# Performance work log

Hardware: AMD Instinct MI355X
Metric: run time of the kernel (lower is better)

Reference implementation:

```python
"""Hybrid bidirectional encoder layer: macaron SwiGLU pair around a gated parallel token-mixing sub-layer
(dilated sliding-window attention mixture + FNet Fourier mixing + memory cross-attention), sandwich RMSNorm,
shared T5 relative-position bias table.

Inputs: x_prompt (BATCH, SEQ, D_MODEL), x_sample (DEC_BATCH, DEC_SEQ, D_MODEL),
        mem_prompt (BATCH, MEM_TOKENS, D_MODEL), mem_sample (DEC_BATCH, MEM_TOKENS, D_MODEL), weights.
Outputs: (y_prompt (BATCH, SEQ, D_MODEL), y_sample (DEC_BATCH, DEC_SEQ, D_MODEL)).
"""
import math
import jax, jax.numpy as jnp
from jax import lax

D_MODEL = 2048
BATCH = 16
SEQ = 2048
DEPTH = 1
DEC_BATCH = 4
DEC_SEQ = 4096

DILATED_GROUPS = ((128, 1), (512, 4), (2048, 16))
N_DIL_GROUPS = 3
GROUP_HEADS = 4
ATTN_HEAD_DIM = 128
ATTN_HEADS = N_DIL_GROUPS * GROUP_HEADS
ATTN_WIDTH = ATTN_HEADS * ATTN_HEAD_DIM
ATTN_OUT = GROUP_HEADS * ATTN_HEAD_DIM
FNET_GROUPS = 4
FNET_GROUP_DIM = 256
FNET_WIDTH = FNET_GROUPS * FNET_GROUP_DIM
MEM_TOKENS = 256
MEM_HEADS = 4
MEM_HEAD_DIM = 256
MEM_WIDTH = MEM_HEADS * MEM_HEAD_DIM
IN_WIDTH = 3 * ATTN_WIDTH + FNET_WIDTH + MEM_WIDTH
N_BRANCHES = 3
D_FF = 5632
N_BUCKETS = 32
MAX_EXACT = 8
REL_MAX_DIST = 1024
RMS_EPS = 1e-6
NEG_INF = -1e30


def _rms(x, g):
    xf = x.astype(jnp.float32)
    y = xf * lax.rsqrt(jnp.mean(xf * xf, axis=-1, keepdims=True) + RMS_EPS)
    return (y * g.astype(jnp.float32)).astype(x.dtype)


def _swiglu(h, w_in, w_out):
    a, b = jnp.split(h @ w_in, 2, axis=-1)
    return (jax.nn.silu(a) * b) @ w_out


def _t5_bucket(rel):
    half = N_BUCKETS // 2
    n = jnp.abs(rel)
    nf = jnp.maximum(n, 1).astype(jnp.float32)
    large = MAX_EXACT + (jnp.log(nf / MAX_EXACT) / math.log(REL_MAX_DIST / MAX_EXACT)
                         * (half - MAX_EXACT)).astype(jnp.int32)
    large = jnp.minimum(large, half - 1)
    return jnp.where(rel > 0, half, 0) + jnp.where(n < MAX_EXACT, n, large)


def _dilated_group(q, k, v, window, dil, bias_table):
    B, S, H, E = q.shape
    L = S // dil
    R = window // (2 * dil)
    nblk = -(-L // R)
    Lp = nblk * R

    def sub(t):
        return t.reshape(B, L, dil, H, E).transpose(0, 2, 1, 3, 4)

    qs = jnp.pad(sub(q), ((0, 0), (0, 0), (0, Lp - L), (0, 0), (0, 0))).reshape(B, dil, nblk, R, H, E)

    def key_blocks(t):
        tp = jnp.pad(sub(t), ((0, 0), (0, 0), (R, Lp - L + R), (0, 0), (0, 0)))
        tp = tp.reshape(B, dil, nblk + 2, R, H, E)
        return jnp.concatenate([tp[:, :, :-2], tp[:, :, 1:-1], tp[:, :, 2:]], axis=3)

    kb = key_blocks(k)
    vb = key_blocks(v)
    s_idx = jnp.arange(R)[:, None]
    t_idx = jnp.arange(3 * R)[None, :]
    delta = t_idx - R - s_idx
    bias = bias_table[_t5_bucket(delta * dil)].transpose(2, 0, 1).astype(jnp.float32)
    key_sub = jnp.arange(nblk)[:, None, None] * R - R + t_idx[None]
    valid = (jnp.abs(delta) <= R)[None] & (key_sub >= 0) & (key_sub < L)

    logits = jnp.einsum('bdnqhe,bdnkhe->bdnhqk', qs, kb).astype(jnp.float32) * (E ** -0.5) + bias
    logits = jnp.where(valid[:, None], logits, NEG_INF)
    m = jnp.max(logits, axis=-1, keepdims=True)
    p = jnp.exp(logits - m)
    den = jnp.sum(p, axis=-1, keepdims=True)
    o = jnp.einsum('bdnhqk,bdnkhe->bdnqhe', p / den, vb.astype(jnp.float32))
    lse = (m + jnp.log(den))[..., 0]
    o = o.reshape(B, dil, Lp, H, E)[:, :, :L].transpose(0, 2, 1, 3, 4).reshape(B, S, H, E)
    lse = lse.transpose(0, 1, 2, 4, 3).reshape(B, dil, Lp, H)[:, :, :L].transpose(0, 2, 1, 3).reshape(B, S, H)
    return o, lse


def _dilated_mixture(q, k, v, rel_bias):
    B, S = q.shape[:2]
    outs, lses = [], []
    for g, (window, dil) in enumerate(DILATED_GROUPS):
        o, lse = _dilated_group(q[:, :, g], k[:, :, g], v[:, :, g], window, dil,
                                rel_bias[:, g * GROUP_HEADS:(g + 1) * GROUP_HEADS])
        outs.append(o)
        lses.append(lse)
    alpha = jax.nn.softmax(jnp.stack(lses, axis=0), axis=0)
    o = jnp.sum(alpha[..., None] * jnp.stack(outs, axis=0), axis=0)
    return o.reshape(B, S, ATTN_OUT).astype(q.dtype)


def _fourier(u):
    B, S, _ = u.shape
    ug = u.reshape(B, S, FNET_GROUPS, FNET_GROUP_DIM).astype(jnp.float32)
    f = jnp.fft.fft2(ug, axes=(1, 3), norm="ortho").real
    return f.reshape(B, S, FNET_WIDTH).astype(u.dtype)


def _memory(q_m, mem, mem_norm, w_mem_kv):
    B, S, _ = q_m.shape
    M = mem.shape[1]
    kv = (_rms(mem, mem_norm) @ w_mem_kv).reshape(B, M, 2, MEM_HEADS, MEM_HEAD_DIM)
    q = q_m.reshape(B, S, MEM_HEADS, MEM_HEAD_DIM)
    logits = jnp.einsum('bshe,bmhe->bhsm', q, kv[:, :, 0]).astype(jnp.float32) * (MEM_HEAD_DIM ** -0.5)
    p = jax.nn.softmax(logits, axis=-1)
    o = jnp.einsum('bhsm,bmhe->bshe', p, kv[:, :, 1].astype(jnp.float32))
    return o.reshape(B, S, MEM_WIDTH).astype(q_m.dtype)


def _layer(x, mem, rel_bias, f1_pre, f1_wi, f1_wo, f1_post, mix_pre, mem_norm, w_in, w_mem_kv,
           w_gate, b_gate, w_pa, w_pf, w_pm, w_out, mix_post, f2_pre, f2_wi, f2_wo, f2_post):
    B, S, D = x.shape
    x = x + 0.5 * _rms(_swiglu(_rms(x, f1_pre), f1_wi, f1_wo), f1_post)
    h = _rms(x, mix_pre)
    z = h @ w_in
    qkv_a = z[..., :3 * ATTN_WIDTH].reshape(B, S, 3, N_DIL_GROUPS, GROUP_HEADS, ATTN_HEAD_DIM)
    u_f = z[..., 3 * ATTN_WIDTH:3 * ATTN_WIDTH + FNET_WIDTH]
    q_m = z[..., 3 * ATTN_WIDTH + FNET_WIDTH:]
    a = _dilated_mixture(qkv_a[:, :, 0], qkv_a[:, :, 1], qkv_a[:, :, 2], rel_bias)
    f = _fourier(u_f)
    m = _memory(q_m, mem, mem_norm, w_mem_kv)
    gates = jax.nn.sigmoid((h @ w_gate + b_gate).astype(jnp.float32)).astype(x.dtype).reshape(B, S, N_BRANCHES, D)
    merged = gates[:, :, 0] * (a @ w_pa) + gates[:, :, 1] * (f @ w_pf) + gates[:, :, 2] * (m @ w_pm)
    x = x + _rms(merged @ w_out, mix_post)
    x = x + 0.5 * _rms(_swiglu(_rms(x, f2_pre), f2_wi, f2_wo), f2_post)
    return x


def setup_inputs(seed: int = 0) -> dict:
    key = jax.random.key(seed)
    ks = jax.random.split(key, 32)
    f32 = jnp.float32

    def w(k, shape, fan_in):
        return jax.random.normal(k, shape, f32) * (fan_in ** -0.5)

    def gain(k):
        return 1.0 + 0.01 * jax.random.normal(k, (DEPTH, D_MODEL), f32)

    return {
        "x_prompt": jax.random.normal(ks[0], (BATCH, SEQ, D_MODEL), f32),
        "x_sample": jax.random.normal(ks[1], (DEC_BATCH, DEC_SEQ, D_MODEL), f32),
        "mem_prompt": jax.random.normal(ks[2], (BATCH, MEM_TOKENS, D_MODEL), f32),
        "mem_sample": jax.random.normal(ks[3], (DEC_BATCH, MEM_TOKENS, D_MODEL), f32),
        "rel_bias": 0.1 * jax.random.normal(ks[4], (N_BUCKETS, ATTN_HEADS), f32),
        "ffn1_norm_pre": gain(ks[5]),
        "ffn1_w_in": w(ks[6], (DEPTH, D_MODEL, 2 * D_FF), D_MODEL),
        "ffn1_w_out": w(ks[7], (DEPTH, D_FF, D_MODEL), D_FF),
        "ffn1_norm_post": gain(ks[8]),
        "mix_norm_pre": gain(ks[9]),
        "mem_norm": gain(ks[10]),
        "w_in": w(ks[11], (DEPTH, D_MODEL, IN_WIDTH), D_MODEL),
        "w_mem_kv": w(ks[12], (DEPTH, D_MODEL, 2 * MEM_WIDTH), D_MODEL),
        "w_gate": w(ks[13], (DEPTH, D_MODEL, N_BRANCHES * D_MODEL), D_MODEL),
        "b_gate": 0.01 * jax.random.normal(ks[14], (DEPTH, N_BRANCHES * D_MODEL), f32),
        "w_proj_attn": w(ks[15], (DEPTH, ATTN_OUT, D_MODEL), ATTN_OUT),
        "w_proj_fnet": w(ks[16], (DEPTH, FNET_WIDTH, D_MODEL), FNET_WIDTH),
        "w_proj_mem": w(ks[17], (DEPTH, MEM_WIDTH, D_MODEL), MEM_WIDTH),
        "w_out": w(ks[18], (DEPTH, D_MODEL, D_MODEL), D_MODEL),
        "mix_norm_post": gain(ks[19]),
        "ffn2_norm_pre": gain(ks[20]),
        "ffn2_w_in": w(ks[21], (DEPTH, D_MODEL, 2 * D_FF), D_MODEL),
        "ffn2_w_out": w(ks[22], (DEPTH, D_FF, D_MODEL), D_FF),
        "ffn2_norm_post": gain(ks[23]),
    }


def reference(x_prompt, x_sample, mem_prompt, mem_sample, rel_bias,
              ffn1_norm_pre, ffn1_w_in, ffn1_w_out, ffn1_norm_post,
              mix_norm_pre, mem_norm, w_in, w_mem_kv, w_gate, b_gate,
              w_proj_attn, w_proj_fnet, w_proj_mem, w_out, mix_norm_post,
              ffn2_norm_pre, ffn2_w_in, ffn2_w_out, ffn2_norm_post):
    y_prompt = x_prompt
    y_sample = x_sample
    for l in range(DEPTH):
        lw = (ffn1_norm_pre[l], ffn1_w_in[l], ffn1_w_out[l], ffn1_norm_post[l],
              mix_norm_pre[l], mem_norm[l], w_in[l], w_mem_kv[l], w_gate[l], b_gate[l],
              w_proj_attn[l], w_proj_fnet[l], w_proj_mem[l], w_out[l], mix_norm_post[l],
              ffn2_norm_pre[l], ffn2_w_in[l], ffn2_w_out[l], ffn2_norm_post[l])
        y_prompt = _layer(y_prompt, mem_prompt, rel_bias, *lw)
        y_sample = _layer(y_sample, mem_sample, rel_bias, *lw)
    return (y_prompt, y_sample)
```

## Files before the change

### kernel.hip

```cpp
#include <hip/hip_runtime.h>
#include <hip/hip_cooperative_groups.h>
#include <cstdio>
#include <cstdint>
namespace cg = cooperative_groups;

#ifndef MK_COOP
#define MK_COOP 1
#endif

#define LAS __attribute__((address_space(3)))
typedef unsigned short bf16_t;
typedef short bf16x8 __attribute__((ext_vector_type(8)));
typedef float f32x4 __attribute__((ext_vector_type(4)));
typedef float f32x16 __attribute__((ext_vector_type(16)));
typedef unsigned u32x4 __attribute__((ext_vector_type(4)));
typedef unsigned u32x2 __attribute__((ext_vector_type(2)));

constexpr int TT = 49152, DM = 2048, DFF = 5632, NIN = 6656, NGT = 6144, CH = 16384, NAFM = 2560;
constexpr int TP = 32768;
constexpr float RMS_EPS = 1e-6f;
constexpr float LOG2E = 1.4426950408889634f;
constexpr size_t MiB = 1u << 20;
constexpr size_t WS_W1U = 1 * MiB;
constexpr size_t WS_W1D = WS_W1U + 44 * MiB;
constexpr size_t WS_YT = WS_W1D + 22 * MiB;
constexpr size_t WS_WIN = WS_YT + 66 * MiB;
constexpr size_t WS_WG = WS_WIN + 26 * MiB;
constexpr size_t WS_WKV = WS_WG + 24 * MiB;
constexpr size_t WS_WP = WS_WKV + 8 * MiB;
constexpr size_t WS_WO = WS_WP + 10 * MiB;
constexpr size_t WS_XN = WS_WO + 8 * MiB;
constexpr size_t WS_H = WS_XN + 192 * MiB;
constexpr size_t WS_ZG = WS_H;
constexpr size_t WS_GG = WS_ZG + 208 * MiB;
constexpr size_t WS_AFM = WS_GG + 192 * MiB;
constexpr size_t WS_LSE = WS_AFM + 80 * MiB;
constexpr size_t WS_MEMN = WS_LSE + 1 * MiB;
constexpr size_t WS_KV = WS_MEMN + 20 * MiB;
constexpr size_t WS_HEND = WS_H + 528 * MiB;
static_assert(WS_KV + 20 * MiB <= WS_HEND, "overlay map");
constexpr size_t WS_DS2 = WS_HEND;
constexpr size_t WS_DS4 = WS_DS2 + 16 * MiB;
constexpr size_t WS_D256 = WS_DS4 + 64 * MiB;
constexpr size_t WS_END = WS_D256 + 1 * MiB;
static_assert(WS_END <= 1024 * MiB, "workspace");

constexpr int LDS_BYTES = 140288;

__device__ __forceinline__ unsigned cvt_pk_bf16(float lo, float hi) { unsigned r; asm volatile("v_cvt_pk_bf16_f32 %0, %1, %2" : "=v"(r) : "v"(lo), "v"(hi)); return r; }
__device__ __forceinline__ float bf_lo(unsigned u) { return __uint_as_float(u << 16); }
__device__ __forceinline__ float bf_hi(unsigned u) { return __uint_as_float(u & 0xffff0000u); }
__device__ __forceinline__ float wave_sum(float v) {
#pragma unroll
    for (int o = 1; o < 64; o <<= 1) v += __shfl_xor(v, o);
    return v;
}
__device__ __forceinline__ float sigmoidf_(float x) { return __builtin_amdgcn_rcpf(1.0f + __builtin_amdgcn_exp2f(-x * LOG2E)); }

namespace pg8 {
constexpr int BM = 256, BK = 64, HALF = 128, HTB = HALF * BK * 2, STAGE_BYTES = 8 * HTB, NXCD = 8, WGM = 4;
__host__ __device__ __forceinline__ int lds_byte(int r, int c) { const int st = (r >> 4) * 2 + (c >> 5), rr = r & 15, cc = c & 31, ob = rr * 64 + cc * 2; return st * 1024 + (ob ^ (((ob >> 9) & 1) << 5)); }
__host__ __device__ __forceinline__ void stage_rc(int b, int& R, int& C) { const int st = b / 1024, sb = b % 1024, swz = sb ^ (((sb >> 9) & 1) << 5); R = (st >> 1) * 16 + swz / 64; C = (st & 1) * 32 + (swz % 64) / 2; }
__host__ __device__ __forceinline__ int perm32(int rho) { const int n = rho >> 4, i = rho & 15; return 8 * (i >> 2) + 4 * n + (i & 3); }

struct Unit { const char* A; const char* B; bf16_t* C; const bf16_t* C2; int nt; int aux; };
struct PN { int pm, pn; };
struct StaticOrder {
    int nM, nN, nwg, G, c;
    __device__ void init(int M, int N, int G_, int c_) { nM = M / BM; nN = N / BM; nwg = nM * nN; G = G_; c = c_; }
    __device__ bool next(int i, PN& u) const {
        const long L = (long)i * G + c; if (L >= nwg) return false;
        int wgid = (int)L; { const int q = nwg / NXCD, r = nwg % NXCD, xcd = wgid % NXCD, off = wgid / NXCD; wgid = (xcd < r ? xcd * (q + 1) : r * (q + 1) + (xcd - r) * q) + off; }
        const int nig = WGM * nN, gid = wgid / nig, fm = gid * WGM, gsz = (nM - fm) < WGM ? (nM - fm) : WGM;
        u.pm = fm + ((wgid % nig) % gsz); u.pn = (wgid % nig) / gsz; return true;
    }
};

// ... 8 lines not shown
#pragma unroll
                for (int n = 0; n < 2; ++n) bv[bj][n] = *(const f32x4*)(bias + u.aux + bj * HALF + wc * 32 + 8 * fq + 4 * n);
        }
#pragma unroll
        for (int ai = 0; ai < 2; ++ai)
#pragma unroll
            for (int m = 0; m < 4; ++m) { bf16_t* rowp = base + (size_t)(ai * HALF + m * 16) * ldc;
#pragma unroll
                for (int bj = 0; bj < 2; ++bj) { f32x4 v0 = acc[ai][bj][m][0], v1 = acc[ai][bj][m][1];
                    if (ACT == 1) { v0 = v0 + bv[bj][0]; v1 = v1 + bv[bj][1];
#pragma unroll
                        for (int e = 0; e < 4; ++e) { v0[e] = sigmoidf_(v0[e]); v1[e] = sigmoidf_(v1[e]); } }
                    u32x4 w; w.x = cvt_pk_bf16(v0[0], v0[1]); w.y = cvt_pk_bf16(v0[2], v0[3]); w.z = cvt_pk_bf16(v1[0], v1[1]); w.w = cvt_pk_bf16(v1[2], v1[3]);
                    *(u32x4*)(rowp + bj * HALF) = w; } }
    }
};
struct EpiSwiGLU {
    int ldc;
    __device__ __forceinline__ void operator()(const f32x4 (&acc)[2][2][4][2], const Unit& u, int wr, int wc, int fr, int fq) const {
        bf16_t* base = u.C + (size_t)(wr * 64 + fr) * ldc + wc * 32 + 8 * fq;
#pragma unroll
        for (int ai = 0; ai < 2; ++ai)
#pragma unroll
            for (int m = 0; m < 4; ++m) { bf16_t* rowp = base + (size_t)(ai * HALF + m * 16) * ldc;
                f32x4 v0, v1;
#pragma unroll
                for (int e = 0; e < 4; ++e) { const float a0 = acc[ai][0][m][0][e], a1 = acc[ai][0][m][1][e];
                    v0[e] = a0 * sigmoidf_(a0) * acc[ai][1][m][0][e]; v1[e] = a1 * sigmoidf_(a1) * acc[ai][1][m][1][e]; }
                u32x4 w; w.x = cvt_pk_bf16(v0[0], v0[1]); w.y = cvt_pk_bf16(v0[2], v0[3]); w.z = cvt_pk_bf16(v1[0], v1[1]); w.w = cvt_pk_bf16(v1[2], v1[3]);
                *(u32x4*)rowp = w; }
    }
};
struct EpiGateRMW {
    int ldc; const float* bias;
    __device__ __forceinline__ void operator()(const f32x4 (&acc)[2][2][4][2], const Unit& u, int wr, int wc, int fr, int fq) const {
        const size_t off0 = (size_t)(wr * 64 + fr) * ldc + wc * 32 + 8 * fq;
        f32x4 bv[2][2];
#pragma unroll
        for (int bj = 0; bj < 2; ++bj)
#pragma unroll
            for (int n = 0; n < 2; ++n) bv[bj][n] = *(const f32x4*)(bias + (u.aux >> 2) + bj * HALF + wc * 32 + 8 * fq + 4 * n);
#pragma unroll
        for (int ai = 0; ai < 2; ++ai)
#pragma unroll
            for (int m = 0; m < 4; ++m) { const size_t ro = off0 + (size_t)(ai * HALF + m * 16) * ldc;
#pragma unroll
                for (int bj = 0; bj < 2; ++bj) {
                    const u32x4 g = *(const u32x4*)(u.C2 + ro + bj * HALF);
                    u32x4 o = (u32x4){0u, 0u, 0u, 0u}; if (u.aux & 3) o = *(const u32x4*)(u.C + ro + bj * HALF);
                    const f32x4 a0 = acc[ai][bj][m][0], a1 = acc[ai][bj][m][1];
                    const f32x4 b0 = bv[bj][0], b1 = bv[bj][1];
                    u32x4 w;
                    w.x = cvt_pk_bf16(bf_lo(o.x) + sigmoidf_(bf_lo(g.x) + b0[0]) * a0[0], bf_hi(o.x) + sigmoidf_(bf_hi(g.x) + b0[1]) * a0[1]);
                    w.y = cvt_pk_bf16(bf_lo(o.y) + sigmoidf_(bf_lo(g.y) + b0[2]) * a0[2], bf_hi(o.y) + sigmoidf_(bf_hi(g.y) + b0[3]) * a0[3]);
                    w.z = cvt_pk_bf16(bf_lo(o.z) + sigmoidf_(bf_lo(g.z) + b1[0]) * a1[0], bf_hi(o.z) + sigmoidf_(bf_hi(g.z) + b1[1]) * a1[1]);
                    w.w = cvt_pk_bf16(bf_lo(o.w) + sigmoidf_(bf_lo(g.w) + b1[2]) * a1[2], bf_hi(o.w) + sigmoidf_(bf_hi(g.w) + b1[3]) * a1[3]);
                    *(u32x4*)(u.C + ro + bj * HALF) = w; } }
    }
};

template <class Epi, class Sched>
__device__ __forceinline__ void gemm_phase(LAS unsigned char* lds, const int tid, const int lda, const int ldb, const Sched& S, const Epi& E) {
    const int wid = __builtin_amdgcn_readfirstlane(tid >> 6), lane = tid & 63, wr = wid >> 2, wc = wid & 3, fr = lane & 15, fq = lane >> 4;
    unsigned voffA[2], voffB[2];
#pragma unroll
    for (int i = 0; i < 2; ++i) { int R, C; stage_rc(tid * 16 + i * 8192, R, C); const int Rb = (R & ~31) + perm32(R & 31);
        voffA[i] = (unsigned)(R * lda + C) * 2u; voffB[i] = (unsigned)(Rb * ldb + C) * 2u; }
    const size_t kstep = (size_t)(BK * 2);
    const size_t hstepA = (size_t)HALF * lda * 2, hstepB = (size_t)HALF * ldb * 2;
    const unsigned ldsw = (unsigned)wid * 1024u;
    const int aoff = lds_byte(wr * 64 + fr, fq * 8), boff = lds_byte(wc * 32 + fr, fq * 8);
#define PG8_SA(b, h) (((b) * 2 + (h)) * HTB)
#define PG8_SB(b, h) ((4 + (b) * 2 + (h)) * HTB)
#define PG8_STAGE(bufoff, gbase, voff) do { _Pragma("unroll") for (int _i = 0; _i < 2; ++_i) \
        __builtin_amdgcn_global_load_lds((const unsigned*)((const char*)(gbase) + (voff)[_i]), (LAS unsigned*)(lds + (bufoff) + ldsw + _i * 8192), 16, 0, 0); } while (0)
#define PG8_LDA(dst, b, h) do { _Pragma("unroll") for (int m = 0; m < 4; ++m) _Pragma("unroll") for (int k = 0; k < 2; ++k) dst[m][k] = *(const LAS bf16x8*)(lds + PG8_SA(b, h) + aoff + m * 2048 + k * 1024); } while (0)
#define PG8_LDB(dst, b, h) do { _Pragma("unroll") for (int n = 0; n < 2; ++n) _Pragma("unroll") for (int k = 0; k < 2; ++k) dst[n][k] = *(const LAS bf16x8*)(lds + PG8_SB(b, h) + boff + n * 2048 + k * 1024); } while (0)
#define PG8_MMA(ai, bj, At, Bt) do { __builtin_amdgcn_s_setprio(1); _Pragma("unroll") for (int m = 0; m < 4; ++m) _Pragma("unroll") for (int n = 0; n < 2; ++n) _Pragma("unroll") for (int k = 0; k < 2; ++k) \
        acc[ai][bj][m][n] = __builtin_amdgcn_mfma_f32_16x16x32_bf16(Bt[n][k], At[m][k], acc[ai][bj][m][n], 0, 0, 0); __builtin_amdgcn_s_setprio(0); } while (0)
#define PG8_WAIT_V(n) asm volatile("s_waitcnt vmcnt(" #n ")" ::: "memory")
#define PG8_WAIT_L(n) asm volatile("s_waitcnt lgkmcnt(" #n ")" ::: "memory")
// ... 53 lines not shown
    PG8_BAR;
#undef PG8_SA
#undef PG8_SB
#undef PG8_STAGE
#undef PG8_LDA
#undef PG8_LDB
#undef PG8_MMA
#undef PG8_WAIT_V
#undef PG8_WAIT_L
#undef PG8_BAR
#undef PG8_SCHED
}
}

struct SchedStd {
    pg8::StaticOrder so; const char* A; const char* B; bf16_t* C; size_t a_tile, b_tile; int ldc, ccols, nt;
    __device__ __forceinline__ bool next(int i, pg8::Unit& u) const {
        pg8::PN p; if (!so.next(i, p)) return false;
        u.A = A + (size_t)p.pm * a_tile; u.B = B + (size_t)p.pn * b_tile; u.C = C + (size_t)p.pm * 256 * ldc + (size_t)p.pn * ccols; u.C2 = nullptr; u.nt = nt; u.aux = p.pn * 256; return true; }
};
struct SchedF1 {
    const char* D; const char* Z; bf16_t* Yt; int S, nunits, G, c;
    __device__ __forceinline__ bool next(int i, pg8::Unit& u) const {
        const int L = i * G + c; if (L >= nunits) return false;
        const int lg = (S == 4096) ? 4 : 3; const int pn = L & ((1 << lg) - 1); int t = L >> lg; const int pm = t & 1; t >>= 1; const int g = t & 3; const int b = t >> 2;
        u.A = D + (size_t)pm * 256 * 256 * 2; u.B = Z + ((size_t)(b * S + pn * 256) * NIN + 4608 + g * 256) * 2;
        u.C = Yt + (size_t)(b * 1024 + g * 256) * (2 * S) + (size_t)pm * S + pn * 256; u.C2 = nullptr; u.nt = 4; u.aux = 0; return true; }
};
struct SchedF2 {
    const char* DS; const char* Yt; bf16_t* AFM; int S, nunits, G, c;
    __device__ __forceinline__ bool next(int i, pg8::Unit& u) const {
        const int L = i * G + c; if (L >= nunits) return false;
        const int lg = (S == 4096) ? 4 : 3; const int pn = L & 3; const int t = L >> 2; const int pm = t & ((1 << lg) - 1); const int b = t >> lg;
        u.A = DS + (size_t)pm * 256 * (2 * S) * 2; u.B = Yt + (size_t)(b * 1024 + pn * 256) * (2 * S) * 2;
        u.C = AFM + (size_t)(b * S + pm * 256) * NAFM + 512 + pn * 256; u.C2 = nullptr; u.nt = (2 * S) >> 6; u.aux = 0; return true; }
};
struct SchedP {
    pg8::StaticOrder so; const char* AFM; const char* WP; bf16_t* Gc;
    __device__ __forceinline__ bool next(int i, pg8::Unit& u) const {
        const int j = i / 3, b = i - 3 * j; pg8::PN p; if (!so.next(j, p)) return false;
        const int koff = (b == 0) ? 0 : (b == 1 ? 512 : 1536);
        u.A = AFM + ((size_t)p.pm * 256 * NAFM + koff) * 2; u.B = WP + ((size_t)p.pn * 256 * NAFM + koff) * 2;
        u.C = Gc + (size_t)p.pm * 256 * NGT + p.pn * 256; u.C2 = u.C + b * 2048; u.nt = (b == 0) ? 8 : 16; u.aux = b + 4 * (b * 2048 + p.pn * 256); return true; }
};

template <bool XIN_BF16, bool XOUT_BF16>
__device__ __forceinline__ void row_op(const bf16_t* y, const void* xin_, void* xout_, bf16_t* xn, const float* g_post, const float* g_pre, float cres, int lane) {
    float v[32];
    if (XIN_BF16) { const bf16_t* xin = (const bf16_t*)xin_;
#pragma unroll
        for (int j = 0; j < 4; ++j) { const u32x4 w = *(const u32x4*)(xin + j * 512 + lane * 8);
            v[j * 8 + 0] = bf_lo(w.x); v[j * 8 + 1] = bf_hi(w.x); v[j * 8 + 2] = bf_lo(w.y); v[j * 8 + 3] = bf_hi(w.y);
            v[j * 8 + 4] = bf_lo(w.z); v[j * 8 + 5] = bf_hi(w.z); v[j * 8 + 6] = bf_lo(w.w); v[j * 8 + 7] = bf_hi(w.w); }
    } else { const float* xin = (const float*)xin_;
#pragma unroll
    for (int j = 0; j < 4; ++j) { const int e0 = j * 512 + lane * 8; const f32x4 a = *(const f32x4*)(xin + e0), b = *(const f32x4*)(xin + e0 + 4);
#pragma unroll
        for (int e = 0; e < 4; ++e) { v[j * 8 + e] = a[e]; v[j * 8 + 4 + e] = b[e]; } }
    }
    if (y) {
        float yv[32]; float ss = 0.f;
#pragma unroll
        for (int j = 0; j < 4; ++j) { const u32x4 w = *(const u32x4*)(y + j * 512 + lane * 8);
            yv[j * 8 + 0] = bf_lo(w.x); yv[j * 8 + 1] = bf_hi(w.x); yv[j * 8 + 2] = bf_lo(w.y); yv[j * 8 + 3] = bf_hi(w.y);
            yv[j * 8 + 4] = bf_lo(w.z); yv[j * 8 + 5] = bf_hi(w.z); yv[j * 8 + 6] = bf_lo(w.w); yv[j * 8 + 7] = bf_hi(w.w); }
#pragma unroll
        for (int i = 0; i < 32; ++i) ss += yv[i] * yv[i];
        ss = wave_sum(ss);
        const float rs = cres * (1.0f / sqrtf(ss * (1.0f / DM) + RMS_EPS));
#pragma unroll
        for (int j = 0; j < 4; ++j) { const int e0 = j * 512 + lane * 8; const f32x4 a = *(const f32x4*)(g_post + e0), b = *(const f32x4*)(g_post + e0 + 4);
#pragma unroll
            for (int e = 0; e < 4; ++e) { v[j * 8 + e] += yv[j * 8 + e] * rs * a[e]; v[j * 8 + 4 + e] += yv[j * 8 + 4 + e] * rs * b[e]; } }
    }
    if (xout_) {
        if (XOUT_BF16) { bf16_t* xout = (bf16_t*)xout_;
// ... 210 lines not shown
    }
    nloc = mine > 0u ? mine : 1u; nx = cnt > 0u ? cnt : 1u;
}
__device__ __forceinline__ void xcd_barrier(const XcdBarrier& b) {
    asm volatile("s_waitcnt vmcnt(0)" ::: "memory");
    __syncthreads();
    if (threadIdx.x == 0) {
        unsigned* bar = b.bar;
        __builtin_amdgcn_s_waitcnt(0);
        unsigned nloc = b.st[0], nx = b.st[1];
        if (nloc == 0u) { xcd_barrier_complete(bar, b.x, nloc, nx); b.st[0] = nloc; b.st[1] = nx; }
        const unsigned old = xb_add(&bar[XB_XSUB(b.x)], 1u);
        const unsigned gen = old / nloc;
        if (old + 1u == (gen + 1u) * nloc) {
            __builtin_amdgcn_fence(__ATOMIC_RELEASE, "agent");
            asm volatile("s_waitcnt vmcnt(0)" ::: "memory");
            const unsigned og = xb_add(&bar[XB_TOP], 1u);
            const unsigned tg = og / nx;
            if (og + 1u == (tg + 1u) * nx) xb_add(&bar[XB_TOPGEN], 1u);
            else XB_SPIN(xb_ld(&bar[XB_TOPGEN]) == tg, bar);
            __builtin_amdgcn_fence(__ATOMIC_ACQUIRE, "agent");
            xb_add(&bar[XB_XGEN(b.x)], 1u);
            asm volatile("s_waitcnt vmcnt(0)" ::: "memory");
        } else {
            XB_SPIN(xb_ld(&bar[XB_XGEN(b.x)]) == gen, bar);
            __builtin_amdgcn_fence(__ATOMIC_ACQUIRE, "agent");
            asm volatile("s_waitcnt vmcnt(0)" ::: "memory");
        }
    }
    __syncthreads();
}

struct Args { const float* in[24]; float* out; unsigned char* ws; int ph_lo, ph_hi, coop, pad; };
constexpr int N_PHASES = 25;

__global__ void __launch_bounds__(512, 2) mk_fwd(Args args) {
    extern __shared__ __attribute__((aligned(16))) unsigned char lds_raw[];
    LAS unsigned char* lds = (LAS unsigned char*)lds_raw;
    const int G = gridDim.x, bx = blockIdx.x;
    unsigned char* ws = args.ws;
    float* out = args.out;
    bf16_t* XN = (bf16_t*)(ws + WS_XN); bf16_t* Hb = (bf16_t*)(ws + WS_H);
    bf16_t* ZG = (bf16_t*)(ws + WS_ZG); bf16_t* GG = (bf16_t*)(ws + WS_GG); bf16_t* AFM = (bf16_t*)(ws + WS_AFM); bf16_t* YT = (bf16_t*)(ws + WS_YT); float* LSE = (float*)(ws + WS_LSE);
    bf16_t* DS2 = (bf16_t*)(ws + WS_DS2); bf16_t* DS4 = (bf16_t*)(ws + WS_DS4); bf16_t* D256 = (bf16_t*)(ws + WS_D256);
    bf16_t* MEMN = (bf16_t*)(ws + WS_MEMN); bf16_t* KV = (bf16_t*)(ws + WS_KV);
#if MK_COOP
    cg::grid_group grid = cg::this_grid();
    volatile LAS unsigned* xst = (volatile LAS unsigned*)(lds + 139264 + 64);
    if (threadIdx.x < 2) xst[threadIdx.x] = 0u;
    __syncthreads();
    const XcdBarrier xbar = xcd_barrier_post((unsigned*)ws, xst);
#endif

#ifndef PROBE_MASK
#define PROBE_MASK 0u
#endif
    for (int pi = args.ph_lo; pi < args.ph_hi; ++pi) {
        int ph = 0; { int acc_ = 0; for (int p_ = 0; p_ < N_PHASES; ++p_) { const int w_ = 1 + (int)((PROBE_MASK >> p_) & 1u); if (pi >= acc_ && pi < acc_ + w_) ph = p_; acc_ += w_; } }
        int tid = threadIdx.x; asm volatile("" : "+v"(tid));
        const int lane = tid & 63, wave = __builtin_amdgcn_readfirstlane(tid >> 6);
        const int gw = bx * 8 + wave, ngw = G * 8;
        const bool mix = (ph >= 4 && ph < 22);
        const int chunk = mix ? (ph - 4) / 6 : 0, mk = mix ? (ph - 4) % 6 : -1;
        const int S = (chunk == 2) ? 4096 : 2048, nseq = (chunk == 2) ? 4 : 8;
        const size_t crow0 = (size_t)chunk * CH;

        if (ph == 0) {
            LAS float* scr = (LAS float*)(lds + wave * 17408);
            convert_weight(args.in[6], DM, 2 * DFF, (bf16_t*)(ws + WS_W1U), DM, 0, true, scr, gw, ngw, lane);
            convert_weight(args.in[7], DFF, DM, (bf16_t*)(ws + WS_W1D), DFF, 0, false, scr, gw, ngw, lane);
            convert_weight(args.in[11], DM, NIN, (bf16_t*)(ws + WS_WIN), DM, 0, false, scr, gw, ngw, lane);
            convert_weight(args.in[13], DM, NGT, (bf16_t*)(ws + WS_WG), DM, 0, false, scr, gw, ngw, lane);
            convert_weight(args.in[12], DM, DM, (bf16_t*)(ws + WS_WKV), DM, 0, false, scr, gw, ngw, lane);
            convert_weight(args.in[15], 512, DM, (bf16_t*)(ws + WS_WP), NAFM, 0, false, scr, gw, ngw, lane);
            convert_weight(args.in[16], 1024, DM, (bf16_t*)(ws + WS_WP), NAFM, 512, false, scr, gw, ngw, lane);
            convert_weight(args.in[17], 1024, DM, (bf16_t*)(ws + WS_WP), NAFM, 1536, false, scr, gw, ngw, lane);
            convert_weight(args.in[18], DM, DM, (bf16_t*)(ws + WS_WO), DM, 0, false, scr, gw, ngw, lane);
            for (int row = gw; row < TT; row += ngw) {
                const float* xr = (row < TP) ? args.in[0] + (size_t)row * DM : args.in[1] + (size_t)(row - TP) * DM;
                row_op<false, false>(nullptr, xr, nullptr, XN + (size_t)row * DM, nullptr, args.in[5], 0.f, lane);
            }
        }
#ifndef DIS_G1
        if (ph == 1 || ph == 22) {
            SchedStd Sd; Sd.so.init(TT, 2 * DFF, G, bx); Sd.A = (const char*)XN; Sd.B = (const char*)(ws + WS_W1U); Sd.C = Hb;
            Sd.a_tile = (size_t)256 * DM * 2; Sd.b_tile = (size_t)256 * DM * 2; Sd.ldc = DFF; Sd.ccols = 128; Sd.nt = DM / 64;
            pg8::EpiSwiGLU E{DFF};
            pg8::gemm_phase<pg8::EpiSwiGLU, SchedStd>(lds, tid, DM, DM, Sd, E);
        }
#endif
#ifndef DIS_G2
        if (ph == 2 || ph == 23 || mk == 0 || mk == 4) {
            const int nrep = (mk == 0) ? (bx >= 128 ? 3 : 2) : 1;
            for (int rep = 0; rep < nrep; ++rep) {
                SchedStd Sd; int lda, ldb;
                if (ph == 2 || ph == 23) { Sd.so.init(TT, DM, G, bx); Sd.A = (const char*)Hb; Sd.B = (const char*)(ws + WS_W1D); Sd.C = XN; lda = DFF; ldb = DFF; Sd.ldc = DM; Sd.nt = DFF / 64; }
                else if (mk == 0 && rep == 0) { Sd.so.init(CH, NIN, G, bx); Sd.A = (const char*)(XN + crow0 * DM); Sd.B = (const char*)(ws + WS_WIN); Sd.C = ZG; lda = DM; ldb = DM; Sd.ldc = NIN; Sd.nt = DM / 64; }
                else if (mk == 0 && rep == 1) { Sd.so.init(CH, NGT, G, bx); Sd.A = (const char*)(XN + crow0 * DM); Sd.B = (const char*)(ws + WS_WG); Sd.C = GG; lda = DM; ldb = DM; Sd.ldc = NGT; Sd.nt = DM / 64; }
                else if (mk == 0) { const int mrow0 = (chunk == 2 ? 16 : chunk * 8) * 256; Sd.so.init(nseq * 256, DM, G - 128, bx - 128); Sd.A = (const char*)(MEMN + (size_t)mrow0 * DM); Sd.B = (const char*)(ws + WS_WKV); Sd.C = KV + (size_t)mrow0 * DM; lda = DM; ldb = DM; Sd.ldc = DM; Sd.nt = DM / 64; }
                else { Sd.so.init(CH, DM, G, bx); Sd.A = (const char*)GG; Sd.B = (const char*)(ws + WS_WO); Sd.C = YT; lda = NGT; ldb = DM; Sd.ldc = DM; Sd.nt = DM / 64; }
                Sd.a_tile = (size_t)256 * lda * 2; Sd.b_tile = (size_t)256 * ldb * 2; Sd.ccols = 256;
                pg8::EpiStore<0> E{Sd.ldc, nullptr};
                pg8::gemm_phase<pg8::EpiStore<0>, SchedStd>(lds, tid, lda, ldb, Sd, E);
            }
        }
#endif
#ifndef DIS_R3
        if (ph == 3) {
            for (int row = gw; row < TT; row += ngw) {
                const float* xr = (row < TP) ? args.in[0] + (size_t)row * DM : args.in[1] + (size_t)(row - TP) * DM;
                row_op<false, true>(XN + (size_t)row * DM, xr, out + (size_t)row * DM, XN + (size_t)row * DM, args.in[8], args.in[9], 0.5f, lane);
            }
            for (int row = gw; row < 5120; row += ngw) {
                const float* xr = (row < 4096) ? args.in[2] + (size_t)row * DM : args.in[3] + (size_t)(row - 4096) * DM;
                row_op<false, false>(nullptr, xr, nullptr, MEMN + (size_t)row * DM, nullptr, args.in[10], 0.f, lane);
            }
            { LAS float* scr = (LAS float*)(lds + wave * 17408);
              convert_weight(args.in[21], DM, 2 * DFF, (bf16_t*)(ws + WS_W1U), DM, 0, true, scr, gw, ngw, lane);
              convert_weight(args.in[22], DFF, DM, (bf16_t*)(ws + WS_W1D), DFF, 0, false, scr, gw, ngw, lane); }
            const int gt = bx * 512 + tid, ngt = G * 512;
            LAS float* ctab = (LAS float*)lds;
            for (int which = 0; which < 2; ++which) {
                const int SS = which ? 4096 : 2048; bf16_t* DS = which ? DS4 : DS2; const float scl = which ? 0.015625f : 0.022097086912079608f; const float inv = 2.0f / (float)SS;
                __syncthreads();
                for (int m_ = tid; m_ < SS; m_ += 512) ctab[m_] = cospif((float)m_ * inv) * scl;
                __syncthreads();
                const int per_row = (2 * SS) / 8, total = SS * per_row;
                for (int idx = gt; idx < total; idx += ngt) { const int j = idx / per_row, k8 = (idx - j * per_row) * 8; float vv[8];
#pragma unroll
                    for (int e = 0; e < 8; ++e) { const int k = k8 + e; const int kk = k & (SS - 1); const int mm = (j * kk + ((k >= SS) ? (SS >> 2) : 0)) & (SS - 1); vv[e] = ctab[mm]; }
                    u32x4 w; w.x = cvt_pk_bf16(vv[0], vv[1]); w.y = cvt_pk_bf16(vv[2], vv[3]); w.z = cvt_pk_bf16(vv[4], vv[5]); w.w = cvt_pk_bf16(vv[6], vv[7]);
                    *(u32x4*)(DS + (size_t)j * (2 * SS) + k8) = w; }
            }
            __syncthreads();
            for (int idx = gt; idx < 512 * 256 / 8; idx += ngt) { const int mrow = idx / 32, c8 = (idx - mrow * 32) * 8; float vv[8];
#pragma unroll
                for (int e = 0; e < 8; ++e) { const int cc = c8 + e; const int mm = ((mrow & 255) * cc) & 255; const float x = (float)mm * (2.0f / 256.0f);
                    vv[e] = (mrow >= 256) ? sinpif(x) * 0.0625f : cospif(x) * 0.0625f; }
                u32x4 w; w.x = cvt_pk_bf16(vv[0], vv[1]); w.y = cvt_pk_bf16(vv[2], vv[3]); w.z = cvt_pk_bf16(vv[4], vv[5]); w.w = cvt_pk_bf16(vv[6], vv[7]);
                *(u32x4*)(D256 + (size_t)mrow * 256 + c8) = w; }
        }
#endif
#ifndef DIS_M1
        if (mk == 1) {
#ifndef DIS_F1
            { SchedF1 Sf{(const char*)D256, (const char*)ZG, YT, S, nseq * 4 * 2 * (S >> 8), G, bx};
              pg8::EpiStore<0> E{2 * S, nullptr};
              pg8::gemm_phase<pg8::EpiStore<0>, SchedF1>(lds, tid, 256, NIN, Sf, E); }
#endif
            LAS float* biasL = (LAS float*)lds;
#ifndef DIS_BIAS
            for (int idx = tid; idx < 12 * 129; idx += 512) { const int h12 = idx / 129, dd = idx - h12 * 129 - 64; const int g = h12 >> 2;
                biasL[h12 * 132 + dd + 64] = args.in[4][t5_bucket(dd * (1 << (2 * g))) * 12 + h12] * LOG2E; }
#endif
            __syncthreads();
#ifndef DIS_DIL
            for (int u = gw; u < 12 * 512; u += ngw) dil_attn_unit(ZG, LSE, biasL, S, u, lane);
#endif
#ifndef DIS_MEM
            for (int u = gw; u < 4 * 512; u += ngw) { const int w = u & 511; const int bglob = (chunk == 2 ? 16 : chunk * 8) + (w * 32) / S;
                mem_attn_unit(ZG, KV + (size_t)bglob * 256 * 2048, AFM, u, lane); }
#endif
            __syncthreads();
        }
#endif
#ifndef DIS_M2
        if (mk == 2) {
            { SchedF2 Sf{(const char*)(chunk == 2 ? DS4 : DS2), (const char*)YT, AFM, S, nseq * (S >> 8) * 4, G, bx};
              pg8::EpiStore<0> E{NAFM, nullptr};
              pg8::gemm_phase<pg8::EpiStore<0>, SchedF2>(lds, tid, 2 * S, 2 * S, Sf, E); }
            for (int t = gw; t < CH; t += ngw) { const int j = lane >> 4, e0 = (lane & 15) * 8;
                const float l0 = LSE[(size_t)t * 12 + j], l1 = LSE[(size_t)t * 12 + 4 + j], l2 = LSE[(size_t)t * 12 + 8 + j];
                const float mxl = fmaxf(l0, fmaxf(l1, l2)); float w0 = __builtin_amdgcn_exp2f(l0 - mxl), w1 = __builtin_amdgcn_exp2f(l1 - mxl), w2 = __builtin_amdgcn_exp2f(l2 - mxl);
                const float iw = 1.0f / (w0 + w1 + w2); w0 *= iw; w1 *= iw; w2 *= iw;
                const bf16_t* zr = ZG + (size_t)t * NIN + j * 128 + e0;
                const u32x4 a = *(const u32x4*)zr, b = *(const u32x4*)(zr + 512), c = *(const u32x4*)(zr + 1024);
                u32x4 o;
                o.x = cvt_pk_bf16(w0 * bf_lo(a.x) + w1 * bf_lo(b.x) + w2 * bf_lo(c.x), w0 * bf_hi(a.x) + w1 * bf_hi(b.x) + w2 * bf_hi(c.x));
                o.y = cvt_pk_bf16(w0 * bf_lo(a.y) + w1 * bf_lo(b.y) + w2 * bf_lo(c.y), w0 * bf_hi(a.y) + w1 * bf_hi(b.y) + w2 * bf_hi(c.y));
                o.z = cvt_pk_bf16(w0 * bf_lo(a.z) + w1 * bf_lo(b.z) + w2 * bf_lo(c.z), w0 * bf_hi(a.z) + w1 * bf_hi(b.z) + w2 * bf_hi(c.z));
                o.w = cvt_pk_bf16(w0 * bf_lo(a.w) + w1 * bf_lo(b.w) + w2 * bf_lo(c.w), w0 * bf_hi(a.w) + w1 * bf_hi(b.w) + w2 * bf_hi(c.w));
                *(u32x4*)(AFM + (size_t)t * NAFM + j * 128 + e0) = o; }
        }
#endif
#ifndef DIS_M4
        if (mk == 3) {
            SchedP Sp; Sp.so.init(CH, DM, G, bx); Sp.AFM = (const char*)AFM; Sp.WP = (const char*)(ws + WS_WP); Sp.Gc = GG;
            pg8::EpiGateRMW E{NGT, args.in[14]};
            pg8::gemm_phase<pg8::EpiGateRMW, SchedP>(lds, tid, NAFM, NAFM, Sp, E);
        }
#endif
#ifndef DIS_R6
        if (mk == 5 || ph == 24) {
            const int r0 = (ph == 24) ? 0 : (int)crow0, nr = (ph == 24) ? TT : CH;
            for (int row = gw; row < nr; row += ngw) { const size_t gr = (size_t)(r0 + row);
                const bf16_t* yr = (ph == 24) ? XN + gr * DM : YT + (size_t)row * DM;
                if (ph == 24) row_op<true, false>(yr, out + gr * DM, out + gr * DM, nullptr, args.in[23], args.in[20], 0.5f, lane);
                else row_op<true, true>(yr, out + gr * DM, out + gr * DM, XN + gr * DM, args.in[19], args.in[20], 1.0f, lane); }
        }
#endif

#if MK_COOP
        if (pi + 1 < args.ph_hi) { if (pi == args.ph_lo) grid.sync(); else xcd_barrier(xbar); }
#endif
    }
}

extern "C" void kernel_launch(void* const* d_in, const int* in_sizes, int n_in, void* d_out, int out_size, void* d_ws, size_t ws_size, hipStream_t stream) {
    static int grid = 0;
    if (grid == 0) {
        if (n_in != 24 || out_size != TT * DM || ws_size < WS_END) { fprintf(stderr, "kernel_launch: unexpected shapes (n_in %d out %d ws %zu)\n", n_in, out_size, ws_size); grid = -1; return; }
        int dev = 0, cus = 0, per_cu = 0;
        hipGetDevice(&dev); hipDeviceGetAttribute(&cus, hipDeviceAttributeMultiprocessorCount, dev);
        if (hipFuncSetAttribute((const void*)mk_fwd, hipFuncAttributeMaxDynamicSharedMemorySize, LDS_BYTES) != hipSuccess) { fprintf(stderr, "kernel_launch: hipFuncSetAttribute failed\n"); grid = -1; return; }
        if (hipOccupancyMaxActiveBlocksPerMultiprocessor(&per_cu, (const void*)mk_fwd, 512, LDS_BYTES) != hipSuccess || per_cu < 1) { fprintf(stderr, "kernel_launch: occupancy query says %d\n", per_cu); per_cu = 1; }
        (void)hipGetLastError();
        grid = cus * 1;
    }
    if (grid < 0) return;
    Args a{};
    for (int i = 0; i < 24; ++i) a.in[i] = (const float*)d_in[i];
    a.out = (float*)d_out; a.ws = (unsigned char*)d_ws;
#if MK_COOP
    (void)hipMemsetAsync(d_ws, 0, 16384, stream);
    a.ph_lo = 0; a.ph_hi = N_PHASES + __builtin_popcount(PROBE_MASK); a.coop = 1;
    void* kargs[] = {&a};
    hipError_t e = hipLaunchCooperativeKernel((const void*)mk_fwd, dim3(grid), dim3(512), kargs, LDS_BYTES, stream);
    if (e != hipSuccess) fprintf(stderr, "cooperative launch failed: %s (grid %d)\n", hipGetErrorString(e), grid);
#else
    for (int ph = 0; ph < N_PHASES; ++ph) {
// ... 6 lines not shown
```

Measured before the change: 10.58 ms.

## Fold real-DFT symmetry into Fourier mixing to halve the DFT GEMM K dimension

```diff
diff --git a/kernel.hip b/kernel.hip
--- a/kernel.hip
+++ b/kernel.hip
@@ -40,9 +40,10 @@
 constexpr size_t WS_HEND = WS_H + 528 * MiB;
 static_assert(WS_KV + 20 * MiB <= WS_HEND, "overlay map");
 constexpr size_t WS_DS2 = WS_HEND;
-constexpr size_t WS_DS4 = WS_DS2 + 16 * MiB;
-constexpr size_t WS_D256 = WS_DS4 + 64 * MiB;
-constexpr size_t WS_END = WS_D256 + 1 * MiB;
+constexpr size_t WS_DS4 = WS_DS2 + 8 * MiB;
+constexpr size_t WS_D256 = WS_DS4 + 32 * MiB;
+constexpr size_t WS_YF = WS_D256 + 1 * MiB;
+constexpr size_t WS_END = WS_YF + 32 * MiB;
 static_assert(WS_END <= 1024 * MiB, "workspace");
 
 constexpr int LDS_BYTES = 140288;
@@ -117,9 +118,9 @@
     }
 };
 struct EpiGateRMW {
-    int ldc; const float* bias;
+    int ldc; const float* bias; int ldg;
     __device__ __forceinline__ void operator()(const f32x4 (&acc)[2][2][4][2], const Unit& u, int wr, int wc, int fr, int fq) const {
-        const size_t off0 = (size_t)(wr * 64 + fr) * ldc + wc * 32 + 8 * fq;
+        const size_t off0 = (size_t)(wr * 64 + fr) * ldc + wc * 32 + 8 * fq, goff0 = (size_t)(wr * 64 + fr) * ldg + wc * 32 + 8 * fq;
         f32x4 bv[2][2];
 #pragma unroll
         for (int bj = 0; bj < 2; ++bj)
@@ -128,10 +129,10 @@
 #pragma unroll
         for (int ai = 0; ai < 2; ++ai)
 #pragma unroll
-            for (int m = 0; m < 4; ++m) { const size_t ro = off0 + (size_t)(ai * HALF + m * 16) * ldc;
+            for (int m = 0; m < 4; ++m) { const size_t ro = off0 + (size_t)(ai * HALF + m * 16) * ldc, go = goff0 + (size_t)(ai * HALF + m * 16) * ldg;
 #pragma unroll
                 for (int bj = 0; bj < 2; ++bj) {
-                    const u32x4 g = *(const u32x4*)(u.C2 + ro + bj * HALF);
+                    const u32x4 g = *(const u32x4*)(u.C2 + go + bj * HALF);
                     u32x4 o = (u32x4){0u, 0u, 0u, 0u}; if (u.aux & 3) o = *(const u32x4*)(u.C + ro + bj * HALF);
                     const f32x4 a0 = acc[ai][bj][m][0], a1 = acc[ai][bj][m][1];
                     const f32x4 b0 = bv[bj][0], b1 = bv[bj][1];
@@ -251,16 +252,16 @@
     __device__ __forceinline__ bool next(int i, pg8::Unit& u) const {
         const int L = i * G + c; if (L >= nunits) return false;
         const int lg = (S == 4096) ? 4 : 3; const int pn = L & 3; const int t = L >> 2; const int pm = t & ((1 << lg) - 1); const int b = t >> lg;
-        u.A = DS + (size_t)pm * 256 * (2 * S) * 2; u.B = Yt + (size_t)(b * 1024 + pn * 256) * (2 * S) * 2;
-        u.C = AFM + (size_t)(b * S + pm * 256) * NAFM + 512 + pn * 256; u.C2 = nullptr; u.nt = (2 * S) >> 6; u.aux = 0; return true; }
+        u.A = DS + (size_t)pm * 256 * S * 2; u.B = Yt + (size_t)(b * 1024 + pn * 256) * S * 2;
+        u.C = AFM + (size_t)(b * S + pm * 256) * NAFM + 512 + pn * 256; u.C2 = nullptr; u.nt = S >> 6; u.aux = 0; return true; }
 };
 struct SchedP {
-    pg8::StaticOrder so; const char* AFM; const char* WP; bf16_t* Gc;
+    pg8::StaticOrder so; const char* AFM; const char* WP; const bf16_t* Gc; bf16_t* Mg;
     __device__ __forceinline__ bool next(int i, pg8::Unit& u) const {
         const int j = i / 3, b = i - 3 * j; pg8::PN p; if (!so.next(j, p)) return false;
         const int koff = (b == 0) ? 0 : (b == 1 ? 512 : 1536);
         u.A = AFM + ((size_t)p.pm * 256 * NAFM + koff) * 2; u.B = WP + ((size_t)p.pn * 256 * NAFM + koff) * 2;
-        u.C = Gc + (size_t)p.pm * 256 * NGT + p.pn * 256; u.C2 = u.C + b * 2048; u.nt = (b == 0) ? 8 : 16; u.aux = b + 4 * (b * 2048 + p.pn * 256); return true; }
+        u.C = Mg + (size_t)p.pm * 256 * DM + p.pn * 256; u.C2 = Gc + (size_t)p.pm * 256 * NGT + b * 2048 + p.pn * 256; u.nt = (b == 0) ? 8 : 16; u.aux = b + 4 * (b * 2048 + p.pn * 256); return true; }
 };
 
 template <bool XIN_BF16, bool XOUT_BF16>
@@ -537,7 +538,7 @@
 }
 
 struct Args { const float* in[24]; float* out; unsigned char* ws; int ph_lo, ph_hi, coop, pad; };
-constexpr int N_PHASES = 25;
+constexpr int N_PHASES = 28;
 
 __global__ void __launch_bounds__(512, 2) mk_fwd(Args args) {
     extern __shared__ __attribute__((aligned(16))) unsigned char lds_raw[];
@@ -548,7 +549,7 @@
     bf16_t* XN = (bf16_t*)(ws + WS_XN); bf16_t* Hb = (bf16_t*)(ws + WS_H);
     bf16_t* ZG = (bf16_t*)(ws + WS_ZG); bf16_t* GG = (bf16_t*)(ws + WS_GG); bf16_t* AFM = (bf16_t*)(ws + WS_AFM); bf16_t* YT = (bf16_t*)(ws + WS_YT); float* LSE = (float*)(ws + WS_LSE);
     bf16_t* DS2 = (bf16_t*)(ws + WS_DS2); bf16_t* DS4 = (bf16_t*)(ws + WS_DS4); bf16_t* D256 = (bf16_t*)(ws + WS_D256);
-    bf16_t* MEMN = (bf16_t*)(ws + WS_MEMN); bf16_t* KV = (bf16_t*)(ws + WS_KV);
+    bf16_t* MEMN = (bf16_t*)(ws + WS_MEMN); bf16_t* KV = (bf16_t*)(ws + WS_KV); bf16_t* YF = (bf16_t*)(ws + WS_YF);
 #if MK_COOP
     cg::grid_group grid = cg::this_grid();
     volatile LAS unsigned* xst = (volatile LAS unsigned*)(lds + 139264 + 64);
@@ -565,8 +566,8 @@
         int tid = threadIdx.x; asm volatile("" : "+v"(tid));
         const int lane = tid & 63, wave = __builtin_amdgcn_readfirstlane(tid >> 6);
         const int gw = bx * 8 + wave, ngw = G * 8;
-        const bool mix = (ph >= 4 && ph < 22);
-        const int chunk = mix ? (ph - 4) / 6 : 0, mk = mix ? (ph - 4) % 6 : -1;
+        const bool mix = (ph >= 4 && ph < 25);
+        const int chunk = mix ? (ph - 4) / 7 : 0, mk = mix ? (ph - 4) % 7 : -1;
         const int S = (chunk == 2) ? 4096 : 2048, nseq = (chunk == 2) ? 4 : 8;
         const size_t crow0 = (size_t)chunk * CH;
 
@@ -587,7 +588,7 @@
             }
         }
 #ifndef DIS_G1
-        if (ph == 1 || ph == 22) {
+        if (ph == 1 || ph == 25) {
             SchedStd Sd; Sd.so.init(TT, 2 * DFF, G, bx); Sd.A = (const char*)XN; Sd.B = (const char*)(ws + WS_W1U); Sd.C = Hb;
             Sd.a_tile = (size_t)256 * DM * 2; Sd.b_tile = (size_t)256 * DM * 2; Sd.ldc = DFF; Sd.ccols = 128; Sd.nt = DM / 64;
             pg8::EpiSwiGLU E{DFF};
@@ -595,15 +596,15 @@
         }
 #endif
 #ifndef DIS_G2
-        if (ph == 2 || ph == 23 || mk == 0 || mk == 4) {
+        if (ph == 2 || ph == 26 || mk == 0 || mk == 5) {
             const int nrep = (mk == 0) ? (bx >= 128 ? 3 : 2) : 1;
             for (int rep = 0; rep < nrep; ++rep) {
                 SchedStd Sd; int lda, ldb;
-                if (ph == 2 || ph == 23) { Sd.so.init(TT, DM, G, bx); Sd.A = (const char*)Hb; Sd.B = (const char*)(ws + WS_W1D); Sd.C = XN; lda = DFF; ldb = DFF; Sd.ldc = DM; Sd.nt = DFF / 64; }
+                if (ph == 2 || ph == 26) { Sd.so.init(TT, DM, G, bx); Sd.A = (const char*)Hb; Sd.B = (const char*)(ws + WS_W1D); Sd.C = XN; lda = DFF; ldb = DFF; Sd.ldc = DM; Sd.nt = DFF / 64; }
                 else if (mk == 0 && rep == 0) { Sd.so.init(CH, NIN, G, bx); Sd.A = (const char*)(XN + crow0 * DM); Sd.B = (const char*)(ws + WS_WIN); Sd.C = ZG; lda = DM; ldb = DM; Sd.ldc = NIN; Sd.nt = DM / 64; }
                 else if (mk == 0 && rep == 1) { Sd.so.init(CH, NGT, G, bx); Sd.A = (const char*)(XN + crow0 * DM); Sd.B = (const char*)(ws + WS_WG); Sd.C = GG; lda = DM; ldb = DM; Sd.ldc = NGT; Sd.nt = DM / 64; }
                 else if (mk == 0) { const int mrow0 = (chunk == 2 ? 16 : chunk * 8) * 256; Sd.so.init(nseq * 256, DM, G - 128, bx - 128); Sd.A = (const char*)(MEMN + (size_t)mrow0 * DM); Sd.B = (const char*)(ws + WS_WKV); Sd.C = KV + (size_t)mrow0 * DM; lda = DM; ldb = DM; Sd.ldc = DM; Sd.nt = DM / 64; }
-                else { Sd.so.init(CH, DM, G, bx); Sd.A = (const char*)GG; Sd.B = (const char*)(ws + WS_WO); Sd.C = YT; lda = NGT; ldb = DM; Sd.ldc = DM; Sd.nt = DM / 64; }
+                else { Sd.so.init(CH, DM, G, bx); Sd.A = (const char*)YT; Sd.B = (const char*)(ws + WS_WO); Sd.C = ZG; lda = DM; ldb = DM; Sd.ldc = DM; Sd.nt = DM / 64; }
                 Sd.a_tile = (size_t)256 * lda * 2; Sd.b_tile = (size_t)256 * ldb * 2; Sd.ccols = 256;
                 pg8::EpiStore<0> E{Sd.ldc, nullptr};
                 pg8::gemm_phase<pg8::EpiStore<0>, SchedStd>(lds, tid, lda, ldb, Sd, E);
@@ -630,12 +631,12 @@
                 __syncthreads();
                 for (int m_ = tid; m_ < SS; m_ += 512) ctab[m_] = cospif((float)m_ * inv) * scl;
                 __syncthreads();
-                const int per_row = (2 * SS) / 8, total = SS * per_row;
+                const int per_row = SS / 8, total = SS * per_row, hS = SS >> 1;
                 for (int idx = gt; idx < total; idx += ngt) { const int j = idx / per_row, k8 = (idx - j * per_row) * 8; float vv[8];
 #pragma unroll
-                    for (int e = 0; e < 8; ++e) { const int k = k8 + e; const int kk = k & (SS - 1); const int mm = (j * kk + ((k >= SS) ? (SS >> 2) : 0)) & (SS - 1); vv[e] = ctab[mm]; }
+                    for (int e = 0; e < 8; ++e) { const int k = k8 + e; const int mm = (k <= hS) ? ((j * k) & (SS - 1)) : ((j * (k - hS) + (SS >> 2)) & (SS - 1)); vv[e] = ctab[mm]; }
                     u32x4 w; w.x = cvt_pk_bf16(vv[0], vv[1]); w.y = cvt_pk_bf16(vv[2], vv[3]); w.z = cvt_pk_bf16(vv[4], vv[5]); w.w = cvt_pk_bf16(vv[6], vv[7]);
-                    *(u32x4*)(DS + (size_t)j * (2 * SS) + k8) = w; }
+                    *(u32x4*)(DS + (size_t)j * SS + k8) = w; }
             }
             __syncthreads();
             for (int idx = gt; idx < 512 * 256 / 8; idx += ngt) { const int mrow = idx / 32, c8 = (idx - mrow * 32) * 8; float vv[8];
@@ -671,9 +672,18 @@
 #endif
 #ifndef DIS_M2
         if (mk == 2) {
-            { SchedF2 Sf{(const char*)(chunk == 2 ? DS4 : DS2), (const char*)YT, AFM, S, nseq * (S >> 8) * 4, G, bx};
-              pg8::EpiStore<0> E{NAFM, nullptr};
-              pg8::gemm_phase<pg8::EpiStore<0>, SchedF2>(lds, tid, 2 * S, 2 * S, Sf, E); }
+            {
+                const int hS = S >> 1, per_row = S / 8, total = nseq * 1024 * per_row; const int gt = bx * 512 + tid, ngt = G * 512;
+                for (int idx = gt; idx < total; idx += ngt) { const int row = idx / per_row, k8 = (idx - row * per_row) * 8; const bf16_t* yr = YT + (size_t)row * (2 * S); float vv[8];
+#pragma unroll
+                    for (int e = 0; e < 8; ++e) { const int kk = k8 + e;
+                        if (kk == 0) vv[e] = bf_lo(yr[0]);
+                        else if (kk < hS) vv[e] = bf_lo(yr[kk]) + bf_lo(yr[S - kk]);
+                        else if (kk == hS) vv[e] = bf_lo(yr[hS]);
+                        else { const int sidx = kk - hS; vv[e] = bf_lo(yr[S + sidx]) - bf_lo(yr[2 * S - sidx]); } }
+                    u32x4 w; w.x = cvt_pk_bf16(vv[0], vv[1]); w.y = cvt_pk_bf16(vv[2], vv[3]); w.z = cvt_pk_bf16(vv[4], vv[5]); w.w = cvt_pk_bf16(vv[6], vv[7]);
+                    *(u32x4*)(YF + (size_t)row * S + k8) = w; }
+            }
             for (int t = gw; t < CH; t += ngw) { const int j = lane >> 4, e0 = (lane & 15) * 8;
                 const float l0 = LSE[(size_t)t * 12 + j], l1 = LSE[(size_t)t * 12 + 4 + j], l2 = LSE[(size_t)t * 12 + 8 + j];
                 const float mxl = fmaxf(l0, fmaxf(l1, l2)); float w0 = __builtin_amdgcn_exp2f(l0 - mxl), w1 = __builtin_amdgcn_exp2f(l1 - mxl), w2 = __builtin_amdgcn_exp2f(l2 - mxl);
@@ -688,19 +698,24 @@
                 *(u32x4*)(AFM + (size_t)t * NAFM + j * 128 + e0) = o; }
         }
 #endif
+        if (mk == 3) {
+            SchedF2 Sf{(const char*)(chunk == 2 ? DS4 : DS2), (const char*)YF, AFM, S, nseq * (S >> 8) * 4, G, bx};
+            pg8::EpiStore<0> E{NAFM, nullptr};
+            pg8::gemm_phase<pg8::EpiStore<0>, SchedF2>(lds, tid, S, S, Sf, E);
+        }
 #ifndef DIS_M4
-        if (mk == 3) {
-            SchedP Sp; Sp.so.init(CH, DM, G, bx); Sp.AFM = (const char*)AFM; Sp.WP = (const char*)(ws + WS_WP); Sp.Gc = GG;
-            pg8::EpiGateRMW E{NGT, args.in[14]};
+        if (mk == 4) {
+            SchedP Sp; Sp.so.init(CH, DM, G, bx); Sp.AFM = (const char*)AFM; Sp.WP = (const char*)(ws + WS_WP); Sp.Gc = GG; Sp.Mg = YT;
+            pg8::EpiGateRMW E{DM, args.in[14], NGT};
             pg8::gemm_phase<pg8::EpiGateRMW, SchedP>(lds, tid, NAFM, NAFM, Sp, E);
         }
 #endif
 #ifndef DIS_R6
-        if (mk == 5 || ph == 24) {
-            const int r0 = (ph == 24) ? 0 : (int)crow0, nr = (ph == 24) ? TT : CH;
+        if (mk == 6 || ph == 27) {
+            const int r0 = (ph == 27) ? 0 : (int)crow0, nr = (ph == 27) ? TT : CH;
             for (int row = gw; row < nr; row += ngw) { const size_t gr = (size_t)(r0 + row);
-                const bf16_t* yr = (ph == 24) ? XN + gr * DM : YT + (size_t)row * DM;
-                if (ph == 24) row_op<true, false>(yr, out + gr * DM, out + gr * DM, nullptr, args.in[23], args.in[20], 0.5f, lane);
+                const bf16_t* yr = (ph == 27) ? XN + gr * DM : ZG + (size_t)row * DM;
+                if (ph == 27) row_op<true, false>(yr, out + gr * DM, out + gr * DM, nullptr, args.in[23], args.in[20], 0.5f, lane);
                 else row_op<true, true>(yr, out + gr * DM, out + gr * DM, XN + gr * DM, args.in[19], args.in[20], 1.0f, lane); }
         }
 #endif
```

Result: no change. 10.47 ms (-1.1%).
